# Optimization experiments

Measured on AMD Instinct MI355X. Metric: run time of the kernel, lower is better.

The kernel has to match this reference:

```python
import math
import jax, jax.numpy as jnp
from jax import lax


D_MODEL = 2048
BATCH = 4
SEQ = 4096
DEPTH = 4

GRID_W = 64
CTX_LEN = 256
BRANCH_WIDTH = D_MODEL // 2
N_BRANCH = 3
A_DH = 64
A_DV = 2 * A_DH
A_HEADS = BRANCH_WIDTH // A_DV
A_QK_WIDTH = A_HEADS * 2 * A_DH
A_SCALE = A_DH ** -0.5
A_Q_BLOCK = 128
ROPE_THETA = 10000.0
ROPE_PAIRS = A_DH // 4
LAMBDA_STD = 0.1
B_CHUNK = 128
B_GROUPS = 8
B_GDIM = BRANCH_WIDTH // B_GROUPS
C_WINDOWS = (2, 4, 8, 16)
C_GROUPS = len(C_WINDOWS)
C_GDIM = BRANCH_WIDTH // C_GROUPS
FFN_HIDDEN = ((8 * D_MODEL + 3 * 256 - 1) // (3 * 256)) * 256
ALPHA = (2 * DEPTH) ** 0.25
BETA = (8 * DEPTH) ** -0.25
LN_EPS = 1e-6
Q_OFF = 0
K_OFF = Q_OFF + A_QK_WIDTH
V_OFF = K_OFF + A_QK_WIDTH
V_END = V_OFF + BRANCH_WIDTH
BU_OFF = V_END
C_OFF = BU_OFF + 2 * BRANCH_WIDTH
G_OFF = C_OFF + BRANCH_WIDTH
IN_WIDTH = G_OFF + N_BRANCH * D_MODEL


f32 = jnp.float32


def norm_only(x):
    xf = x.astype(f32)
    mu = jnp.mean(xf, -1, keepdims=True)
    var = jnp.mean(jnp.square(xf - mu), -1, keepdims=True)
    return ((xf - mu) * lax.rsqrt(var + LN_EPS)).astype(x.dtype)


def layer_norm(x, g, b):
    xf = x.astype(f32)
    mu = jnp.mean(xf, -1, keepdims=True)
    var = jnp.mean(jnp.square(xf - mu), -1, keepdims=True)
    return ((xf - mu) * lax.rsqrt(var + LN_EPS) * g + b).astype(x.dtype)


def rms_norm(x, g):
    xf = x.astype(f32)
    return (xf * lax.rsqrt(jnp.mean(jnp.square(xf), -1, keepdims=True) + LN_EPS) * g).astype(x.dtype)


def adaln(cond, w, b, n_chunks):
    width = n_chunks * D_MODEL
    return jax.nn.silu(cond) @ w[:, :width] + b[:width]


def axial_rope_tables(row, col):
    inv = ROPE_THETA ** (-jnp.arange(ROPE_PAIRS, dtype=f32) / ROPE_PAIRS)
    ang = jnp.stack([row.astype(f32)[:, None] * inv, col.astype(f32)[:, None] * inv], axis=1)
    return jnp.cos(ang), jnp.sin(ang)


def apply_rope(x, cos, sin):
    xr = x.reshape(x.shape[:-1] + (2, 2, ROPE_PAIRS)).astype(f32)
    x1, x2 = xr[..., 0, :], xr[..., 1, :]
    cb, sb = cos[:, None, None], sin[:, None, None]
    out = jnp.stack([x1 * cb - x2 * sb, x1 * sb + x2 * cb], axis=-2)
    return out.reshape(x.shape).astype(x.dtype)


def heads_qk(z):
    return z.reshape(z.shape[0], z.shape[1], A_HEADS, 2, A_DH)


def heads_v(z):
    return z.reshape(z.shape[0], z.shape[1], A_HEADS, A_DV)


def diff_attention(q, k, v, lam):
    s = jnp.einsum('bqhmd,bkhmd->bhmqk', q, k).astype(f32) * A_SCALE
    p = jax.nn.softmax(s, axis=-1)
    a = (p[:, :, 0] - lam * p[:, :, 1]).astype(v.dtype)
    return jnp.einsum('bhqk,bkhd->bqhd', a, v)


def latent_diff_attention(q, k, v, lam):
    bsz, n, h, m, d = q.shape
    nblk = n // A_Q_BLOCK
    qb = jnp.moveaxis(q.reshape(bsz, nblk, A_Q_BLOCK, h, m, d), 1, 0)
    ob = lax.map(lambda blk: diff_attention(blk, k, v, lam), qb)
    return jnp.moveaxis(ob, 0, 1).reshape(bsz, n, h, v.shape[-1])


def diff_post(o, g, lam_init):
    o = rms_norm(o, g) * (1.0 - lam_init)
    return o.reshape(o.shape[0], o.shape[1], BRANCH_WIDTH)


def gmlp_branch(z_uv, ln_g, ln_b, w_s, b_s):
    z = jax.nn.gelu(z_uv, approximate=False)
    u, v = z[..., :BRANCH_WIDTH], z[..., BRANCH_WIDTH:]
    v = layer_norm(v, ln_g, ln_b)
    bsz, n, _ = v.shape
    v = v.reshape(bsz, n // B_CHUNK, B_CHUNK, B_GROUPS, B_GDIM)
    s = jnp.einsum('gij,bnjgc->bnigc', w_s, v) + b_s.T[:, :, None]
    return u * s.reshape(bsz, n, BRANCH_WIDTH)


def pool_branch(z, w_pool, scale):
    bsz, n, _ = z.shape
    zf = z.reshape(bsz, n, C_GROUPS, C_GDIM).astype(f32)
    cs = jnp.concatenate([jnp.zeros_like(zf[:, :1]), jnp.cumsum(zf, axis=1)], axis=1)
    t = jnp.arange(n)
    pooled = []
    for g, w in enumerate(C_WINDOWS):
        lo = jnp.clip(t - w // 2, 0, n)
        hi = jnp.clip(t - w // 2 + w, 0, n)
        cs_g = cs[:, :, g]
        pooled.append((cs_g[:, hi] - cs_g[:, lo]) / (hi - lo).astype(f32)[None, :, None])
    d = (jnp.stack(pooled, axis=2) - zf).astype(z.dtype)
    y = jnp.einsum('blgc,gcd->blgd', d, w_pool)
    return y.reshape(bsz, n, BRANCH_WIDTH) * scale


def merge_branches(z_gate, y_a, y_b, y_c, w_branch, w_out):
    bsz, n, _ = z_gate.shape
    ys = jnp.stack([y_a, y_b, y_c], axis=2)
    proj = jnp.einsum('blnw,nwd->blnd', ys, w_branch)
    gates = jax.nn.sigmoid(z_gate.reshape(bsz, n, N_BRANCH, D_MODEL))
    return jnp.sum(gates * proj, axis=2) @ w_out


def swiglu(h, w_gu, w_down):
    z = h @ w_gu
    return (jax.nn.silu(z[..., :FFN_HIDDEN]) * z[..., FFN_HIDDEN:]) @ w_down


def setup_inputs(seed: int = 0) -> dict:
    key = jax.random.key(seed)
    ks = jax.random.split(key, 24)

    def nrm(k, shape, scale):
        return jax.random.normal(k, shape, f32) * scale

    return {
        'x': nrm(ks[0], (BATCH, SEQ, D_MODEL), 1.0),
        'c': nrm(ks[1], (BATCH, D_MODEL), 1.0),
        'ctx': nrm(ks[2], (BATCH, CTX_LEN, D_MODEL), 1.0),
        'c_ctx': nrm(ks[3], (D_MODEL,), 1.0),
        'w_ada': nrm(ks[4], (DEPTH, D_MODEL, 6 * D_MODEL), 0.5 * D_MODEL ** -0.5),
        'b_ada': nrm(ks[5], (DEPTH, 6 * D_MODEL), 0.02),
        'w_in': nrm(ks[6], (DEPTH, D_MODEL, IN_WIDTH), D_MODEL ** -0.5),
        'lam_qk': nrm(ks[7], (DEPTH, 4, A_DH), LAMBDA_STD),
        'subln_g': 1.0 + nrm(ks[8], (DEPTH, A_DV), 0.1),
        'gmlp_ln_g': 1.0 + nrm(ks[9], (DEPTH, BRANCH_WIDTH), 0.1),
        'gmlp_ln_b': nrm(ks[10], (DEPTH, BRANCH_WIDTH), 0.02),
        'w_spatial': nrm(ks[11], (DEPTH, B_GROUPS, B_CHUNK, B_CHUNK), B_CHUNK ** -0.5),
        'b_spatial': 1.0 + nrm(ks[12], (DEPTH, B_GROUPS, B_CHUNK), 0.1),
        'w_pool': nrm(ks[13], (DEPTH, C_GROUPS, C_GDIM, C_GDIM), C_GDIM ** -0.5),
        'pool_scale': 1.0 + nrm(ks[14], (DEPTH, BRANCH_WIDTH), 0.1),
        'w_branch': nrm(ks[15], (DEPTH, N_BRANCH, BRANCH_WIDTH, D_MODEL), BRANCH_WIDTH ** -0.5),
        'w_out': nrm(ks[16], (DEPTH, D_MODEL, D_MODEL), BETA * D_MODEL ** -0.5),
        'ln1_g': 1.0 + nrm(ks[17], (DEPTH, D_MODEL), 0.1),
        'ln1_b': nrm(ks[18], (DEPTH, D_MODEL), 0.02),
        'w_gu': nrm(ks[19], (DEPTH, D_MODEL, 2 * FFN_HIDDEN), D_MODEL ** -0.5),
        'w_down': nrm(ks[20], (DEPTH, FFN_HIDDEN, D_MODEL), BETA * FFN_HIDDEN ** -0.5),
        'ln2_g': 1.0 + nrm(ks[21], (DEPTH, D_MODEL), 0.1),
        'ln2_b': nrm(ks[22], (DEPTH, D_MODEL), 0.02),
    }


def reference(x, c, ctx, c_ctx, w_ada, b_ada, w_in, lam_qk, subln_g, gmlp_ln_g, gmlp_ln_b,
              w_spatial, b_spatial, w_pool, pool_scale, w_branch, w_out, ln1_g, ln1_b,
              w_gu, w_down, ln2_g, ln2_b):
    n_lat = x.shape[1]
    rows = n_lat // GRID_W
    row = jnp.repeat(jnp.arange(rows), GRID_W)
    col = jnp.tile(jnp.arange(GRID_W), rows)
    cos, sin = axial_rope_tables(row, col)

    x = norm_only(x)
    ctx = norm_only(ctx)

    for l in range(DEPTH):
        last = l == DEPTH - 1
        lam_init = 0.8 - 0.6 * math.exp(-0.3 * l)
        lq = lam_qk[l].astype(f32)
        lam = jnp.exp(jnp.sum(lq[0] * lq[1])) - jnp.exp(jnp.sum(lq[2] * lq[3])) + lam_init

        sh_m, sc_m, g_m, sh_f, sc_f, g_f = jnp.split(adaln(c, w_ada[l], b_ada[l], 6)[:, None, :], 6, axis=-1)
        n_ctx_mod = 2 if last else 6
        mods_c = jnp.split(adaln(c_ctx, w_ada[l], b_ada[l], n_ctx_mod), n_ctx_mod, axis=-1)

        h = x * (1.0 + sc_m) + sh_m
        hc = ctx * (1.0 + mods_c[1]) + mods_c[0]
        z = h @ w_in[l]
        if last:
            zc_kv = hc @ w_in[l][:, K_OFF:V_END]
        else:
            zc = hc @ w_in[l]
            zc_kv = zc[..., K_OFF:V_END]
        k_c = heads_qk(zc_kv[..., :A_QK_WIDTH])
        v_c = heads_v(zc_kv[..., A_QK_WIDTH:])

        q = apply_rope(heads_qk(z[..., Q_OFF:K_OFF]), cos, sin)
        k = apply_rope(heads_qk(z[..., K_OFF:V_OFF]), cos, sin)
        v = heads_v(z[..., V_OFF:V_END])
        k_all = jnp.concatenate([k_c, k], axis=1)
        v_all = jnp.concatenate([v_c, v], axis=1)
        y_a = diff_post(latent_diff_attention(q, k_all, v_all, lam), subln_g[l], lam_init)
        y_b = gmlp_branch(z[..., BU_OFF:C_OFF], gmlp_ln_g[l], gmlp_ln_b[l], w_spatial[l], b_spatial[l])
        y_c = pool_branch(z[..., C_OFF:G_OFF], w_pool[l], pool_scale[l])
        out = merge_branches(z[..., G_OFF:], y_a, y_b, y_c, w_branch[l], w_out[l])
        x = layer_norm(ALPHA * x + g_m * out, ln1_g[l], ln1_b[l])

        hf = x * (1.0 + sc_f) + sh_f
        x = layer_norm(ALPHA * x + g_f * swiglu(hf, w_gu[l], w_down[l]), ln2_g[l], ln2_b[l])

        if not last:
            _, _, g_mc, sh_fc, sc_fc, g_fc = mods_c
            q_c = heads_qk(zc[..., Q_OFF:K_OFF])
            y_ac = diff_post(diff_attention(q_c, k_c, v_c, lam), subln_g[l], lam_init)
            y_bc = gmlp_branch(zc[..., BU_OFF:C_OFF], gmlp_ln_g[l], gmlp_ln_b[l], w_spatial[l], b_spatial[l])
            y_cc = pool_branch(zc[..., C_OFF:G_OFF], w_pool[l], pool_scale[l])
            out_c = merge_branches(zc[..., G_OFF:], y_ac, y_bc, y_cc, w_branch[l], w_out[l])
            ctx = layer_norm(ALPHA * ctx + g_mc * out_c, ln1_g[l], ln1_b[l])
            hfc = ctx * (1.0 + sc_fc) + sh_fc
            ctx = layer_norm(ALPHA * ctx + g_fc * swiglu(hfc, w_gu[l], w_down[l]), ln2_g[l], ln2_b[l])

    return x
```

## Files before the change

### kernel.hip

```cpp
#include <hip/hip_runtime.h>
#include <cstdio>
#include <cstdint>
#include <cmath>
namespace pg8 {
#define PG8_LAS __attribute__((address_space(3)))
typedef unsigned short bf16_t;
typedef short bf16x8 __attribute__((ext_vector_type(8)));
typedef float f32x4 __attribute__((ext_vector_type(4)));
typedef unsigned u32x4 __attribute__((ext_vector_type(4)));
constexpr int BM = 256, BK = 64, HALF = 128, HTB = HALF * BK * 2  , STAGE_BYTES = 8 * HTB, NXCD = 8, WGM = 8;

__host__ __device__ __forceinline__ int lds_byte(int r, int c) { const int st = (r >> 4) * 2 + (c >> 5), rr = r & 15, cc = c & 31, ob = rr * 64 + cc * 2; return st * 1024 + (ob ^ (((ob >> 9) & 1) << 5)); }
__host__ __device__ __forceinline__ void stage_rc(int b, int& R, int& C) { const int st = b / 1024, sb = b % 1024, swz = sb ^ (((sb >> 9) & 1) << 5); R = (st >> 1) * 16 + swz / 64; C = (st & 1) * 32 + (swz % 64) / 2; }
__host__ __device__ __forceinline__ int perm32(int rho) { const int n = rho >> 4, i = rho & 15; return 8 * (i >> 2) + 4 * n + (i & 3); }

struct Unit { int pm, pn, ka; };
struct Gemm { const bf16_t* A; const bf16_t* Bt; int M, N, K, lda, ldb; };

struct StaticOrder {
    int nM, nN, nwg, G, c;
    __host__ __device__ void init(int M, int N, int G_, int c_) { nM = M / BM; nN = N / BM; nwg = nM * nN; G = G_; c = c_; }
    __host__ __device__ bool next(int i, Unit& u) const {
        const long L = (long)i * G + c; if (L >= nwg) return false;
        int wgid = (int)L; { const int q = nwg / NXCD, r = nwg % NXCD, xcd = wgid % NXCD, off = wgid / NXCD; wgid = (xcd < r ? xcd * (q + 1) : r * (q + 1) + (xcd - r) * q) + off; }
        const int nig = WGM * nN, gid = wgid / nig, fm = gid * WGM, gsz = (nM - fm) < WGM ? (nM - fm) : WGM;
        u.pm = fm + ((wgid % nig) % gsz); u.pn = (wgid % nig) / gsz; u.ka = 0; return true;
    }
    __device__ __forceinline__ void a_ready(const Unit&) const {}
    __device__ __forceinline__ void done(const Unit&) const {}
};

struct SplitOrder {
    int nsplit, klen, G, c, pm0, ntile;
    __host__ __device__ void init(int pm0_, int ntile_, int nsplit_, int klen_, int G_, int c_) { pm0 = pm0_; ntile = ntile_; nsplit = nsplit_; klen = klen_; G = G_; c = c_; }
    __host__ __device__ bool next(int i, Unit& u) const { const int L = i * G + c; if (L >= ntile * nsplit) return false; const int tt = L / nsplit; u.pm = pm0 + (tt & 3); u.pn = tt >> 2; u.ka = (L - tt * nsplit) * klen; return true; }
    __device__ __forceinline__ void a_ready(const Unit&) const {}
    __device__ __forceinline__ void done(const Unit&) const {}
};
__device__ __forceinline__ unsigned cvt_pk_bf16(float lo, float hi) { unsigned r; asm volatile("v_cvt_pk_bf16_f32 %0, %1, %2" : "=v"(r) : "v"(lo), "v"(hi)); return r; }
typedef float f32x2 __attribute__((ext_vector_type(2)));
__device__ __forceinline__ f32x2 gelu_pk(f32x2 v) {
    const f32x2 av = __builtin_elementwise_abs(v), d = av * 0.2316418882f + 1.0f;
    f32x2 t; t.x = __builtin_amdgcn_rcpf(d.x); t.y = __builtin_amdgcn_rcpf(d.y);
    f32x2 q = t * 0.5307027145f + (-0.7265760135f); q = q * t + 0.7107068705f; q = q * t + (-0.142248368f); q = q * t + 0.127414796f; q = q * t;
    const f32x2 s = (v * v) * (-0.72134752044f);
    f32x2 e; e.x = __builtin_amdgcn_exp2f(s.x); e.y = __builtin_amdgcn_exp2f(s.y);
    const f32x2 m = v * (q * e), r = v - m;
    f32x2 o; o.x = v.x < 0.f ? m.x : r.x; o.y = v.y < 0.f ? m.y : r.y; return o;
}

typedef unsigned u32x2 __attribute__((ext_vector_type(2)));
__device__ __forceinline__ float bf_lo(unsigned w) { return __uint_as_float(w << 16); }
__device__ __forceinline__ float bf_hi(unsigned w) { return __uint_as_float(w & 0xffff0000u); }
__device__ __forceinline__ void store8_bf16(bf16_t* p, const f32x4 v0, const f32x4 v1) {
    u32x4 w; w.x = cvt_pk_bf16(v0[0], v0[1]); w.y = cvt_pk_bf16(v0[2], v0[3]); w.z = cvt_pk_bf16(v1[0], v1[1]); w.w = cvt_pk_bf16(v1[2], v1[3]); *(u32x4*)p = w;
}
__device__ __forceinline__ float sigmoid_f(float x) { return __builtin_amdgcn_rcpf(1.0f + __builtin_amdgcn_exp2f(x * -1.4426950408889634f)); }

struct EpiInProj {
    static constexpr bool PERM = true, AFTER_DRAIN = false; static constexpr int KSEG = 0;
    bf16_t* Z; const float* rope; float qscale; int ldc; int nlat; bf16_t* Kb; bf16_t* Vb;
    __device__ __forceinline__ void kseg(f32x4 (&)[2][2][4][2], const Unit&, int, int, int, int, int) const {}
    __device__ __forceinline__ void operator()(const f32x4 (&acc)[2][2][4][2], const Unit& u, int wr, int wc, int fr, int fq) const {
        const int pn = u.pn; const int row0 = u.pm * BM + wr * 64 + fr; const int col0 = pn * BM + wc * 32 + 8 * fq;
        if (pn < 8) {
            const float sc = pn < 4 ? qscale : 1.0f;
#pragma unroll
            for (int ai = 0; ai < 2; ++ai)
#pragma unroll
                for (int m = 0; m < 4; ++m) {
                    const int row = row0 + ai * HALF + m * 16; const int t = row & 4095; const int pos = (wc & 1) ? (t & 63) : (t >> 6);
                    f32x4 cs0 = *(const f32x4*)(rope + (pos * 16 + 4 * fq) * 2), cs1 = *(const f32x4*)(rope + (pos * 16 + 4 * fq) * 2 + 4);
                    if (row >= nlat) { cs0 = (f32x4){1.f, 0.f, 1.f, 0.f}; cs1 = cs0; }
                    bf16_t* rowp = Z + (size_t)row * ldc + col0;
                    if (pn >= 4) { const int bb = row < nlat ? (row >> 12) : ((row - nlat) >> 8), key = row < nlat ? 256 + (row & 4095) : ((row - nlat) & 255);
                        rowp = Kb + ((size_t)(bb * 8 + 2 * (pn - 4)) * 4352 + key) * 128 + wc * 32 + 8 * fq; }
#pragma unroll
                    for (int bj = 0; bj < 2; ++bj) {
                        const f32x4 a = acc[ai][bj][m][0], b = acc[ai][bj][m][1];
                        f32x4 o0, o1;
                        o0[0] = (a[0] * cs0[0] - a[1] * cs0[1]) * sc; o0[1] = (a[0] * cs0[1] + a[1] * cs0[0]) * sc;
                        o0[2] = (a[2] * cs0[2] - a[3] * cs0[3]) * sc; o0[3] = (a[2] * cs0[3] + a[3] * cs0[2]) * sc;
                        o1[0] = (b[0] * cs1[0] - b[1] * cs1[1]) * sc; o1[1] = (b[0] * cs1[1] + b[1] * cs1[0]) * sc;
                        o1[2] = (b[2] * cs1[2] - b[3] * cs1[3]) * sc; o1[3] = (b[2] * cs1[3] + b[3] * cs1[2]) * sc;
                        store8_bf16(rowp + (pn >= 4 ? (size_t)bj * 4352 * 128 : (size_t)bj * HALF), o0, o1);
                    }
                }
        } else if (pn < 12) {
#pragma unroll
            for (int ai = 0; ai < 2; ++ai)
#pragma unroll
                for (int m = 0; m < 4; ++m) { const int row = row0 + ai * HALF + m * 16; const int bb = row < nlat ? (row >> 12) : ((row - nlat) >> 8), key = row < nlat ? 256 + (row & 4095) : ((row - nlat) & 255);
                    bf16_t* rowp = Vb + ((size_t)(bb * 8 + 2 * (pn - 8)) * 4352 + key) * 128 + wc * 32 + 8 * fq;
#pragma unroll
                    for (int bj = 0; bj < 2; ++bj) store8_bf16(rowp + (size_t)bj * 4352 * 128, acc[ai][bj][m][0], acc[ai][bj][m][1]); }
        } else if (pn >= 20 && pn < 24) {
#pragma unroll
            for (int ai = 0; ai < 2; ++ai)
#pragma unroll
                for (int m = 0; m < 4; ++m) { bf16_t* rowp = Z + (size_t)(row0 + ai * HALF + m * 16) * ldc + col0;
#pragma unroll
                    for (int bj = 0; bj < 2; ++bj) store8_bf16(rowp + bj * HALF, acc[ai][bj][m][0], acc[ai][bj][m][1]); }
        } else if (pn < 20) {
#pragma unroll
            for (int ai = 0; ai < 2; ++ai)
#pragma unroll
                for (int m = 0; m < 4; ++m) { bf16_t* rowp = Z + (size_t)(row0 + ai * HALF + m * 16) * ldc + col0;
#pragma unroll
                    for (int bj = 0; bj < 2; ++bj) { const f32x4 v0 = acc[ai][bj][m][0], v1 = acc[ai][bj][m][1];
                        const f32x2 a = gelu_pk((f32x2){v0[0], v0[1]}), b = gelu_pk((f32x2){v0[2], v0[3]}), c = gelu_pk((f32x2){v1[0], v1[1]}), d = gelu_pk((f32x2){v1[2], v1[3]});
                        store8_bf16(rowp + bj * HALF, (f32x4){a.x, a.y, b.x, b.y}, (f32x4){c.x, c.y, d.x, d.y}); } }
        } else {
#pragma unroll
            for (int ai = 0; ai < 2; ++ai)
#pragma unroll
                for (int m = 0; m < 4; ++m) { bf16_t* rowp = Z + (size_t)(row0 + ai * HALF + m * 16) * ldc + col0;
#pragma unroll
// ... 458 lines not shown
        *(f32x4*)(F.mods + ((size_t)l * 5 + g) * INW + j) = sm; }
}
__device__ __forceinline__ void phase_a1(Frame& F) {
    const int gw = F.vcu * NWAVES + __builtin_amdgcn_readfirstlane(F.ltid() >> 6), NGW = F.G * NWAVES;
#pragma nounroll
    for (int l = 0; l < (TAILWORK ? 1 : DEPTH); ++l) ada_partial_layer(F, l, gw, NGW);
#pragma nounroll
    for (int l = 0; l < (TAILWORK ? 1 : DEPTH); ++l) cvt_layer(F, l, gw, NGW);
    for (int it = gw; it < (DEPTH * 8 * 128 * 128) / 512; it += NGW) { const size_t e = (size_t)it * 512 + (F.ltid() & 63) * 8;
        const f32x4 a = *(const f32x4*)(F.w_sp + e), b = *(const f32x4*)(F.w_sp + e + 4);
        v4u o; o.x = pk2(a[0], a[1]); o.y = pk2(a[2], a[3]); o.z = pk2(b[0], b[1]); o.w = pk2(b[2], b[3]); *(v4u*)(F.Wsp + e) = o; }
    if (gw == 0) {
        for (int e = (F.ltid() & 63); e < 1024; e += 64) { const int pos = e >> 4, pr = e & 15;
            const double ang = (double)pos * rope_inv(pr); const double twopi = 6.283185307179586476925286766559;
            const double kq = __builtin_rint(ang / twopi); const double rr = ang - kq * twopi; const double r2 = rr * rr;
            double sn = 1.0, cs = 1.0;
#pragma unroll
            for (int n = 14; n >= 1; --n) { sn = 1.0 - sn * r2 / (double)((2 * n) * (2 * n + 1)); cs = 1.0 - cs * r2 / (double)((2 * n - 1) * (2 * n)); }
            sn *= rr;
            F.rope[2 * e] = (float)cs; F.rope[2 * e + 1] = (float)sn; }
    }
}
__device__ __forceinline__ void phase_a2(Frame& F) {
#pragma nounroll
    for (int l = 0; l < (TAILWORK ? 1 : DEPTH); ++l) mods_reduce_layer(F, l); }
__device__ __forceinline__ void ln_row(const float* src, const bf16* tadd, const float* part, int npart, const float* gam, const float* bet, float* xo, float xs, bf16* ho, const float* sc, const float* sh, int lane) {
    f32x4 v[8]; float s = 0.f;
#pragma unroll
    for (int j = 0; j < 8; ++j) v[j] = *(const GAS f32x4*)(src + 4 * lane + 256 * j);
    if (tadd) {
#pragma unroll
        for (int j = 0; j < 8; ++j) { const v2u t2 = *(const GAS v2u*)(tadd + 4 * lane + 256 * j); v[j] += (f32x4){bflo(t2.x), bfhi(t2.x), bflo(t2.y), bfhi(t2.y)}; } }
    for (int p = 0; p < npart; ++p) {
#pragma unroll
        for (int j = 0; j < 8; ++j) v[j] += *(const GAS f32x4*)(part + (size_t)p * 1024 * D + 4 * lane + 256 * j); }
#pragma unroll
    for (int j = 0; j < 8; ++j) s += (v[j][0] + v[j][1]) + (v[j][2] + v[j][3]);
    const float mean = wave_sum(s) * (1.f / D); float s2 = 0.f;
#pragma unroll
    for (int j = 0; j < 8; ++j) { v[j] = v[j] - mean; s2 += (v[j][0] * v[j][0] + v[j][1] * v[j][1]) + (v[j][2] * v[j][2] + v[j][3] * v[j][3]); }
    const float rstd = 1.0f / sqrtf(wave_sum(s2) * (1.f / D) + LN_EPS);
#pragma unroll
    for (int j = 0; j < 8; ++j) { const int col = 4 * lane + 256 * j; f32x4 xn = v[j] * rstd;
        if (gam) xn = xn * *(const f32x4*)(gam + col) + *(const f32x4*)(bet + col);
        if (xo) *(GAS f32x4*)(xo + col) = xn * xs;
        if (ho) { const f32x4 hv = xn * (1.0f + *(const f32x4*)(sc + col)) + *(const f32x4*)(sh + col); v2u o; o.x = pk2(hv[0], hv[1]); o.y = pk2(hv[2], hv[3]); *(GAS v2u*)(ho + col) = o; } }
}
__device__ __forceinline__ int row_group(int row) { return row < MLAT ? (row >> 12) : 4; }
__device__ __forceinline__ void phase_a3(Frame& F) {
    const int gw = F.vcu * NWAVES + __builtin_amdgcn_readfirstlane(F.ltid() >> 6), NGW = F.G * NWAVES;
    for (int row = gw; row < MTOT; row += NGW) { const float* src = row < MLAT ? F.x + (size_t)row * D : F.ctx + (size_t)(row - MLAT) * D; const float* md = F.mods + (size_t)row_group(row) * INW;
        ln_row(src, nullptr, nullptr, 0, nullptr, nullptr, F.X + (size_t)row * D, ALPHA, F.HA + (size_t)row * D, md + D, md, (F.ltid() & 63)); }
}
__device__ __forceinline__ void phase_ln(Frame& F, const float* gam, const float* bet, int nrows, bool to_out, bool want_h, int lm, int moff, int nsplit) {
    const int gw = F.vcu * NWAVES + __builtin_amdgcn_readfirstlane(F.ltid() >> 6), NGW = F.G * NWAVES;
    for (int row = gw; row < nrows; row += NGW) { const float* md = F.mods + ((size_t)lm * 5 + row_group(row)) * INW + moff;
        ln_row(F.X + (size_t)row * D, row < MLAT ? F.Y + (size_t)row * D : nullptr, (const float*)(F.Z + (size_t)100 * MiB) + (size_t)(row - MLAT) * D, row >= MLAT ? nsplit : 0, gam, bet, to_out ? F.out + (size_t)row * D : F.X + (size_t)row * D, to_out ? 1.0f : ALPHA, want_h ? F.HA + (size_t)row * D : nullptr, md + D, md, (F.ltid() & 63)); }
}

constexpr int AT_KB = 0, AT_VB = 32768, AT_TILE = 16384, AT_XB = 65536;
__device__ __forceinline__ s16x4 vtr(const LAS unsigned char* p) { typedef short v4i16_t __attribute__((ext_vector_type(4))); return __builtin_bit_cast(s16x4, __builtin_amdgcn_ds_read_tr16_b64_v4i16((LAS v4i16_t*)p)); }
__device__ __forceinline__ float max3f(float a, float b, float c) { float r; asm("v_max3_f32 %0, %1, %2, %3" : "=v"(r) : "v"(a), "v"(b), "v"(c)); return r; }
__device__ __forceinline__ void glds16(const void* gsrc, unsigned lds_dst) { unsigned keep;
    asm volatile("s_mov_b32 %0, m0\n\ts_mov_b32 m0, %2\n\ts_nop 0\n\tglobal_load_lds_dwordx4 %1, off\n\ts_mov_b32 m0, %0" : "=&s"(keep) : "v"(gsrc), "s"(lds_dst) : "memory"); }
#define AT_WAITV(n) asm volatile("s_waitcnt vmcnt(" #n ")" ::: "memory")
#define AT_BAR() asm volatile("s_waitcnt lgkmcnt(0)\n\ts_barrier" ::: "memory")
__device__ __forceinline__ void attn_unit(Frame& F, int b, int h, int qb, bool ctxq, float lam, float oscale, const float* subg) {
    int lane_ = (F.ltid() & 63); asm volatile("" : "+v"(lane_));
    const int lane = lane_, wid = __builtin_amdgcn_readfirstlane(F.ltid() >> 6), r32 = lane & 31, hi = lane >> 5, m = wid >> 2, qg = wid & 3; const bool lead = wid < 4;
    const bf16* Z = F.Z;
    const int qrow = (ctxq ? MLAT + b * CTXL : b * SEQ) + qb * 128 + qg * 32 + r32;
    bf16x8 qf[4];
#pragma unroll
    for (int d0 = 0; d0 < 4; ++d0) qf[d0] = *(const GAS bf16x8*)(Z + (size_t)qrow * INW + Q_OFF + h * 128 + m * 64 + d0 * 16 + hi * 8);
    const int NT = ctxq ? 4 : 68;
    const bf16* Kbh = F.KB + (size_t)(b * 8 + h) * 4352 * 128; const bf16* Vbh = F.VB + (size_t)(b * 8 + h) * 4352 * 128;
    const unsigned lds0 = (unsigned)(size_t)F.lds;
    const int prow = 8 * wid + (lane >> 4), ppos = lane & 15;
    const unsigned koff0 = (unsigned)(prow * 128 + ((ppos ^ (prow & 15)) * 8)), koff1 = (unsigned)((prow + 4) * 128 + ((ppos ^ ((prow + 4) & 15)) * 8));
    const unsigned voff0 = (unsigned)(prow * 128 + ((ppos ^ (4 * (prow & 3))) * 8)), voff1 = voff0 + 4 * 128;
    const unsigned kdst = (unsigned)__builtin_amdgcn_readfirstlane((int)(lds0 + AT_KB + wid * 2048)), vdst = (unsigned)__builtin_amdgcn_readfirstlane((int)(lds0 + AT_VB + wid * 2048));
#define AT_DMAK(t, bufo) do { const bf16* tb_ = Kbh + (size_t)(t) * 8192; glds16(tb_ + koff0, kdst + (bufo)); glds16(tb_ + koff1, kdst + (bufo) + 1024); } while (0)
#define AT_DMAV(t, bufo) do { const bf16* tb_ = Vbh + (size_t)(t) * 8192; glds16(tb_ + voff0, vdst + (bufo)); glds16(tb_ + voff1, vdst + (bufo) + 1024); } while (0)
    f32x16 o[4];
#pragma unroll
    for (int db = 0; db < 4; ++db)
#pragma unroll
        for (int r = 0; r < 16; ++r) o[db][r] = 0.f;
    float mref = 0.f, lsum = 0.f;
    f32x16 negm;
#pragma unroll
    for (int r = 0; r < 16; ++r) negm[r] = 0.f;
    const unsigned kaddr0 = AT_KB + r32 * 256 + (((8 * m + hi) ^ (r32 & 15)) << 4);
    const int a4 = (lane & 15) >> 2, cc = 2 * ((lane >> 4) & 1) + ((lane & 3) >> 1);
    const unsigned vaddr0 = AT_VB + (4 * hi + a4) * 256 + ((4 * a4 + cc) << 4) + 8 * (lane & 1);
    __syncthreads();
    AT_DMAK(0, 0); AT_DMAV(0, 0);
    AT_WAITV(2); AT_BAR();
    if (!lead) { if (NT > 1) { AT_DMAK(1, AT_TILE); AT_WAITV(2); } else AT_WAITV(0); AT_BAR(); }
    for (int t = 0; t < NT; ++t) {
        const unsigned bo = (t & 1) ? AT_TILE : 0; const bool more = (t + 1 < NT);
        if (more) { if (lead) AT_DMAK(t + 1, bo ^ AT_TILE); else AT_DMAV(t + 1, bo ^ AT_TILE); }
        unsigned kb_ = kaddr0 + bo, vb_ = vaddr0 + bo; asm volatile("" : "+v"(kb_), "+v"(vb_));
        f32x16 p0, p1;
        { bf16x8 kf[4][2];
#pragma unroll
          for (int d0 = 0; d0 < 4; ++d0) { const unsigned ka = kb_ ^ (unsigned)((2 * d0) << 4); kf[d0][0] = *(const LAS bf16x8*)(F.lds + ka); kf[d0][1] = *(const LAS bf16x8*)(F.lds + ka + 32 * 256); }
          __builtin_amdgcn_sched_barrier(0);
          p0 = __builtin_amdgcn_mfma_f32_32x32x16_bf16(kf[0][0], qf[0], negm, 0, 0, 0);
#pragma unroll
// ... 160 lines not shown
      float sum[8] = {0.f, 0.f, 0.f, 0.f, 0.f, 0.f, 0.f, 0.f};
#pragma unroll
      for (int k = 0; k < W; ++k) { const v4u a = rw[k]; sum[0] += bflo(a.x); sum[1] += bfhi(a.x); sum[2] += bflo(a.y); sum[3] += bfhi(a.y); sum[4] += bflo(a.z); sum[5] += bfhi(a.z); sum[6] += bflo(a.w); sum[7] += bfhi(a.w); }
#pragma unroll
      for (int i = 0; i < 8; ++i) { const int p = p0 + i; const int lo = p - HW < 0 ? 0 : p - HW; const int hi = p - HW + W > seqlen ? seqlen : p - HW + W; const float inv = 1.0f / (float)(hi - lo);
          const v4u zz = rw[i + HW];
          v4u o; o.x = pk2(sum[0] * inv - bflo(zz.x), sum[1] * inv - bfhi(zz.x)); o.y = pk2(sum[2] * inv - bflo(zz.y), sum[3] * inv - bfhi(zz.y));
          o.z = pk2(sum[4] * inv - bflo(zz.z), sum[5] * inv - bfhi(zz.z)); o.w = pk2(sum[6] * inv - bflo(zz.w), sum[7] * inv - bfhi(zz.w));
          *(LAS v4u*)(dt + (tg * 8 + i) * PL_DP + ch * 16) = o;
          if (i < 7) { const v4u a = rw[i + W], b = rw[i];
              sum[0] += bflo(a.x) - bflo(b.x); sum[1] += bfhi(a.x) - bfhi(b.x); sum[2] += bflo(a.y) - bflo(b.y); sum[3] += bfhi(a.y) - bfhi(b.y);
              sum[4] += bflo(a.z) - bflo(b.z); sum[5] += bfhi(a.z) - bfhi(b.z); sum[6] += bflo(a.w) - bflo(b.w); sum[7] += bfhi(a.w) - bfhi(b.w); } } }
    __syncthreads();
    { f32x4 acc[2][8];
#pragma unroll
      for (int a = 0; a < 2; ++a)
#pragma unroll
          for (int tt = 0; tt < 8; ++tt) acc[a][tt] = (f32x4){0.f, 0.f, 0.f, 0.f};
#pragma unroll
      for (int ks = 0; ks < 8; ++ks) {
#pragma unroll
          for (int tt = 0; tt < 8; ++tt) { const bf16x8 bfr = *(const LAS bf16x8*)(dt + (tt * 16 + fr) * PL_DP + (ks * 32 + fq * 8) * 2);
              acc[0][tt] = __builtin_amdgcn_mfma_f32_16x16x32_bf16(wa[ks][0], bfr, acc[0][tt], 0, 0, 0); acc[1][tt] = __builtin_amdgcn_mfma_f32_16x16x32_bf16(wa[ks][1], bfr, acc[1][tt], 0, 0, 0); } }
      const float* ps = F.pool_scale + (size_t)l * BW + GI * 256;
#pragma unroll
      for (int a = 0; a < 2; ++a) { const int dd = wid * 32 + a * 16 + 4 * fq; const f32x4 sc = *(const f32x4*)(ps + dd);
#pragma unroll
          for (int tt = 0; tt < 8; ++tt) { const f32x4 v = acc[a][tt] * sc; v2u wv; wv.x = cvtpk(v[0], v[1]); wv.y = cvtpk(v[2], v[3]);
              *(GAS v2u*)(F.Y + (size_t)(row0 + tt * 16 + fr) * YW + 2 * BW + GI * 256 + dd) = wv; } } }
}
__device__ __forceinline__ void pool_dispatch(Frame& F, int row0, int g, int l) {
    if (g == 0) pool_unit<0>(F, row0, l); else if (g == 1) pool_unit<1>(F, row0, l); else if (g == 2) pool_unit<2>(F, row0, l); else pool_unit<3>(F, row0, l);
}

#ifndef MIXM
#define MIXM 7
#endif
__device__ __forceinline__ void phase_mixers(Frame& F, int l, float lam_init) {
    const bool last = (l == DEPTH - 1);
    float d01 = 0.f, d23 = 0.f; const float* lq = F.lam_qk + (size_t)l * 256;
    for (int i = 0; i < 64; ++i) { d01 += lq[i] * lq[64 + i]; d23 += lq[128 + i] * lq[192 + i]; }
    const float lam = __expf(d01) - __expf(d23) + lam_init; const float oscale = 1.0f - lam_init;
    const float* subg = F.subln_g + (size_t)l * 128;
#ifndef REP_ATT
#define REP_ATT 1
#endif
#ifndef REP_GP
#define REP_GP 1
#endif
#pragma nounroll
    for (int i = 0; i < 5 * REP_ATT; ++i) { const int uid = F.vcu + F.G * (i % 5);
        if (!(MIXM & 1)) continue;
        if (uid < 1024) attn_unit(F, uid >> 8, (uid >> 5) & 7, uid & 31, false, lam, oscale, subg);
        else if (!last && uid < 1088) attn_unit(F, (uid - 1024) >> 4, ((uid - 1024) >> 1) & 7, uid & 1, true, lam, oscale, subg); }
    const int nchunk = last ? MLAT / 128 : MTOT / 128;
#pragma nounroll
    for (int rgp = 0; rgp < REP_GP; ++rgp) {
    if (MIXM & 2) for (int cidx = F.G - 1 - F.vcu; cidx < nchunk; cidx += F.G) gmlp_unit(F, cidx * 128, l);
    if (MIXM & 4) { const int nfree = F.G - nchunk, npool = nchunk * 4;
        if (nfree > 0 && F.G == 256) {
            if (F.vcu < nfree) { for (int k = 0; k < 4; ++k) { const int u = F.vcu * 4 + k; if (u < npool) pool_dispatch(F, (u >> 2) * 128, u & 3, l); } }
            else { for (int u = nfree * 4 + (F.vcu - nfree); u < npool; u += nchunk) pool_dispatch(F, (u >> 2) * 128, u & 3, l); }
        } else { for (int u = F.vcu; u < npool; u += F.G) pool_dispatch(F, (u >> 2) * 128, u & 3, l); } }
    }
    __syncthreads();
}

#ifndef MK_ONE_LAUNCH
#define MK_ONE_LAUNCH 1
#endif
constexpr int NPHASE = 3 + 8 * DEPTH;
struct Args { const float* in[23]; float* out; unsigned char* ws; int ph_lo, ph_hi; float lam_init[4]; };
__global__ void __launch_bounds__(NWAVES * 64, 2) fwd(Args args) {
    extern __shared__ __attribute__((aligned(16))) unsigned char lds[];
    Frame F;
    F.lds = (LAS unsigned char*)lds;
    F.MISC = (volatile LAS unsigned*)(F.lds + MISC_OFF);
    F.G = gridDim.x; { const int bx = blockIdx.x; F.bx = bx; F.vcu = (F.G % 8 == 0) ? (bx % 8) * (F.G / 8) + bx / 8 : bx; }
    unsigned char* ws = args.ws;
    F.ctl = (gu32*)(ws + WS_CTL);
    frame_ptrs(F);
    for (int u = F.ltid(); u < (LDS_BYTES - LDSCTL_OFF) / 4; u += NWAVES * 64) ((LAS unsigned*)(F.lds + LDSCTL_OFF))[u] = 0u;
    __syncthreads();
#if MK_ONE_LAUNCH
    constexpr int lo = 0, hi = NPHASE; constexpr bool use_bar = true;
#else
    const int lo = args.ph_lo, hi = args.ph_hi;
    const bool use_bar = (hi - lo) > 1;
#endif
    XcdBarrier bar; bar.bar = (unsigned*)(F.ctl + CW_BAR); bar.x = 0; bar.st = nullptr;
    if (use_bar) bar = xcd_barrier_post((unsigned*)(F.ctl + CW_BAR), F.MISC + 8);
#ifndef PHM
#define PHM 0xFFFF
#endif
#define IN(k) (lo <= (k) && (k) < hi)
#define KIND(b) ((PHM >> (b)) & 1)
#ifndef REP_MASK
#define REP_MASK 0
#endif
#define NREP(b) (((REP_MASK >> (b)) & 1) ? 2 : 1)
#define BARRIER() do { XcdBarrier b_ = bar; asm volatile("" : "+s"(b_.x)); xcd_barrier(b_); } while (0)
#define SEAM(k) do { if (IN(k) && IN((k) + 1)) BARRIER(); } while (0)

    if (KIND(0) && IN(0)) { for (int rep = 0; rep < NREP(0); ++rep) { frame_ptrs(F); phase_a1(F); if (rep + 1 < NREP(0)) BARRIER(); } } SEAM(0);
    if (KIND(1) && IN(1)) { frame_ptrs(F); phase_a2(F); } SEAM(1);
    if (KIND(2) && IN(2)) { frame_ptrs(F); phase_a3(F); } SEAM(2);

#pragma nounroll
    for (int l = 0; l < DEPTH; ++l) {
        const int pb = 3 + 8 * l; const bool last = (l == DEPTH - 1);
        { int g_ = F.G, v_ = F.vcu, b_ = F.bx; asm volatile("" : "+s"(g_), "+s"(v_), "+s"(b_)); F.G = g_; F.vcu = v_; F.bx = b_; }
        const int Mrows = last ? MLAT : MTOT;
        if (KIND(3) && IN(pb + 0)) for (int rep = 0; rep < NREP(3); ++rep) { if (rep) BARRIER(); frame_ptrs(F);
            pg8::Gemm g{F.HA, F.Win + (size_t)l * INW * D, MTOT, INW, D, D, D}; pg8::StaticOrder S; S.init(MTOT, INW, F.G, F.bx);
            pg8::EpiInProj E{F.Z, F.rope, QSCALE, INW, MLAT, F.KB, F.VB};
            pg8::gemm_phase<pg8::EpiInProj, pg8::StaticOrder, true, true>(F.lds + RING_OFF, g, S, E);
        }
        SEAM(pb + 0);
        if (KIND(4) && IN(pb + 1)) for (int rep = 0; rep < NREP(4); ++rep) { if (rep) BARRIER(); frame_ptrs(F); phase_mixers(F, l, args.lam_init[l]); }
        SEAM(pb + 1);
        if (KIND(5) && IN(pb + 2)) for (int rep = 0; rep < NREP(5); ++rep) { if (rep) BARRIER(); frame_ptrs(F);
            pg8::Gemm g{F.Y, F.Wbr + (size_t)l * D * YW, Mrows, D, YW, YW, YW}; pg8::StaticOrder S; S.init(Mrows, D, F.G, F.bx);
            pg8::EpiGate E{F.Z + G_OFF, INW, F.MG, D};
            pg8::gemm_phase<pg8::EpiGate, pg8::StaticOrder, true, true>(F.lds + RING_OFF, g, S, E);
        }
        SEAM(pb + 2);
        if (KIND(6) && IN(pb + 3)) for (int rep = 0; rep < NREP(6); ++rep) { if (rep) BARRIER(); frame_ptrs(F);
            void* tw = rep ? (void*)(F.Z + (size_t)134 * MiB) : (void*)F.Y;
            { pg8::Gemm g{F.MG, F.Wout + (size_t)l * D * D, MLAT, D, D, D, D}; pg8::StaticOrder S; S.init(MLAT, D, F.G, F.bx);
              pg8::EpiResidT<false> E{F.mods + (size_t)l * 5 * INW + 2 * D, INW, tw, D, 1, MLAT};
              pg8::gemm_phase<pg8::EpiResidT<false>, pg8::StaticOrder, true, true>(F.lds + RING_OFF, g, S, E); }
            if (!last) { pg8::Gemm g{F.MG, F.Wout + (size_t)l * D * D, MTOT, D, 256, D, D}; pg8::SplitOrder S; S.init(MLAT / 256, 32, 8, 256, F.G, F.bx);
              pg8::EpiResidT<true> E{F.mods + (size_t)l * 5 * INW + 2 * D, INW, rep ? (void*)(F.Z + (size_t)170 * MiB) : (void*)(F.Z + (size_t)100 * MiB), D, 256, MLAT};
              pg8::gemm_phase<pg8::EpiResidT<true>, pg8::SplitOrder, true, true>(F.lds + RING_OFF, g, S, E); }
            if (TAILWORK && !last && F.bx >= 32 && rep == 0) ada_partial_layer(F, l + 1, (F.bx - 32) * NWAVES + __builtin_amdgcn_readfirstlane(F.ltid() >> 6), (F.G - 32) * NWAVES);
        }
        SEAM(pb + 3);
        if (KIND(7) && IN(pb + 4)) { frame_ptrs(F); phase_ln(F, F.ln1_g + (size_t)l * D, F.ln1_b + (size_t)l * D, Mrows, false, true, l, 3 * D, last ? 0 : 8); if (TAILWORK && !last) mods_reduce_layer(F, l + 1); }
        SEAM(pb + 4);
        if (KIND(8) && IN(pb + 5)) for (int rep = 0; rep < NREP(8); ++rep) { if (rep) BARRIER(); frame_ptrs(F);
            pg8::Gemm g{F.HA, F.Wgu + (size_t)l * 2 * FFH * D, Mrows, 2 * FFH, D, D, D}; pg8::StaticOrder S; S.init(Mrows, 2 * FFH, F.G, F.bx);
            pg8::EpiSwiglu E{F.Z, FFH};
            pg8::gemm_phase<pg8::EpiSwiglu, pg8::StaticOrder, true, true>(F.lds + RING_OFF, g, S, E);
        }
        SEAM(pb + 5);
        if (KIND(9) && IN(pb + 6)) for (int rep = 0; rep < NREP(9); ++rep) { if (rep) BARRIER(); frame_ptrs(F);
            void* tw = rep ? (void*)(F.Z + (size_t)134 * MiB) : (void*)F.Y;
            { pg8::Gemm g{F.Z, F.Wdn + (size_t)l * D * FFH, MLAT, D, FFH, FFH, FFH}; pg8::StaticOrder S; S.init(MLAT, D, F.G, F.bx);
              pg8::EpiResidT<false> E{F.mods + (size_t)l * 5 * INW + 5 * D, INW, tw, D, 1, MLAT};
              pg8::gemm_phase<pg8::EpiResidT<false>, pg8::StaticOrder, true, true>(F.lds + RING_OFF, g, S, E); }
            if (!last) { pg8::Gemm g{F.Z, F.Wdn + (size_t)l * D * FFH, MTOT, D, FFH / 4, FFH, FFH}; pg8::SplitOrder S; S.init(MLAT / 256, 32, 4, FFH / 4, F.G, F.bx);
              pg8::EpiResidT<true> E{F.mods + (size_t)l * 5 * INW + 5 * D, INW, rep ? (void*)(F.Z + (size_t)170 * MiB) : (void*)(F.Z + (size_t)100 * MiB), D, FFH / 4, MLAT};
              pg8::gemm_phase<pg8::EpiResidT<true>, pg8::SplitOrder, true, true>(F.lds + RING_OFF, g, S, E); }
            if (TAILWORK && !last && F.bx >= 32 && rep == 0) { __syncthreads(); cvt_layer(F, l + 1, (F.bx - 32) * NWAVES + __builtin_amdgcn_readfirstlane(F.ltid() >> 6), (F.G - 32) * NWAVES); }
        }
        SEAM(pb + 6);
        if (KIND(7) && IN(pb + 7)) { frame_ptrs(F); phase_ln(F, F.ln2_g + (size_t)l * D, F.ln2_b + (size_t)l * D, Mrows, last, !last, last ? l : l + 1, 0, last ? 0 : 4); }
        if (!last) SEAM(pb + 7);
    }
#undef IN
#undef SEAM
}

extern "C" void kernel_launch(void* const* d_in, const int* in_sizes, int n_in, void* d_out, int out_size, void* d_ws, size_t ws_size, hipStream_t stream) {
    static int grid = 0;
    if (grid == 0) {
        if (n_in != 23 || in_sizes[0] != MLAT * D || out_size != MLAT * D || ws_size < WS_END) {
            fprintf(stderr, "kernel_launch: unexpected shapes / workspace (n_in %d, in0 %d, out %d, ws %zu, need %zu); nothing launched\n", n_in, n_in > 0 ? in_sizes[0] : -1, out_size, ws_size, (size_t)WS_END); grid = -1; return; }
        int dev = 0, cus = 0, per_cu = 0;
        if (hipGetDevice(&dev) != hipSuccess || hipDeviceGetAttribute(&cus, hipDeviceAttributeMultiprocessorCount, dev) != hipSuccess) { grid = -1; return; }
        if (hipFuncSetAttribute((const void*)fwd, hipFuncAttributeMaxDynamicSharedMemorySize, LDS_BYTES) != hipSuccess) { fprintf(stderr, "kernel_launch: hipFuncSetAttribute failed\n"); grid = -1; return; }
        if (hipOccupancyMaxActiveBlocksPerMultiprocessor(&per_cu, (const void*)fwd, NWAVES * 64, LDS_BYTES) != hipSuccess || per_cu < 1) fprintf(stderr, "kernel_launch: occupancy query reports %d\n", per_cu);
        (void)hipGetLastError();
        grid = cus;
    }
    if (grid < 0) return;
    if (hipMemsetAsync((char*)d_ws + WS_CTL, 0, CTL_ZERO_BYTES, stream) != hipSuccess) return;
    Args a{};
    for (int i = 0; i < 23; ++i) a.in[i] = (const float*)d_in[i];
    a.out = (float*)d_out; a.ws = (unsigned char*)d_ws;
    for (int l = 0; l < DEPTH; ++l) a.lam_init[l] = (float)(0.8 - 0.6 * exp(-0.3 * (double)l));
#if MK_ONE_LAUNCH
    a.ph_lo = 0; a.ph_hi = NPHASE;
    hipLaunchKernelGGL(fwd, dim3(grid), dim3(NWAVES * 64), LDS_BYTES, stream, a);
#else
    for (int p = 0; p < NPHASE; ++p) { a.ph_lo = p; a.ph_hi = p + 1; hipLaunchKernelGGL(fwd, dim3(grid), dim3(NWAVES * 64), LDS_BYTES, stream, a); }
#endif
}
```

Baseline: 12.23 ms.

## Prefetch next LayerNorm row and add tail-work placement and profiling knobs

Rewrites phase_ln so each wave loads the X and Y data for its next latent row while it finishes normalising the current one, hiding global-load latency in the LayerNorm phases. It splits the latent and context row paths and inlines the residual add. It also adds an alternative placement, TAILWORK==2, that moves adaLN and convert tail work into the attention loop. Several probe knobs are added as well (dry epilogue, stagger sleeps, repeated barriers, ALIGN_BIG), all off by default. The prefetch raises register pressure, and the LN path now always applies gamma and beta.

New measurement: 12.23 ms. Within noise of the previous version (-0.0%).

```diff
diff --git a/kernel.hip b/kernel.hip
--- a/kernel.hip
+++ b/kernel.hip
@@ -59,10 +59,20 @@
 
 struct EpiInProj {
     static constexpr bool PERM = true, AFTER_DRAIN = false; static constexpr int KSEG = 0;
-    bf16_t* Z; const float* rope; float qscale; int ldc; int nlat; bf16_t* Kb; bf16_t* Vb;
+    bf16_t* Z; const float* rope; float qscale; int ldc; int nlat; bf16_t* Kb; bf16_t* Vb; int dry;
     __device__ __forceinline__ void kseg(f32x4 (&)[2][2][4][2], const Unit&, int, int, int, int, int) const {}
     __device__ __forceinline__ void operator()(const f32x4 (&acc)[2][2][4][2], const Unit& u, int wr, int wc, int fr, int fq) const {
         const int pn = u.pn; const int row0 = u.pm * BM + wr * 64 + fr; const int col0 = pn * BM + wc * 32 + 8 * fq;
+        if (dry) { float s_ = 0.f;
+#pragma unroll
+            for (int a_ = 0; a_ < 2; ++a_)
+#pragma unroll
+                for (int b_ = 0; b_ < 2; ++b_)
+#pragma unroll
+                    for (int m_ = 0; m_ < 4; ++m_)
+#pragma unroll
+                        for (int n_ = 0; n_ < 2; ++n_) s_ += acc[a_][b_][m_][n_][0];
+            if (s_ != s_) Z[0] = 0; return; }
         if (pn < 8) {
             const float sc = pn < 4 ? qscale : 1.0f;
 #pragma unroll
@@ -627,10 +637,40 @@
     for (int row = gw; row < MTOT; row += NGW) { const float* src = row < MLAT ? F.x + (size_t)row * D : F.ctx + (size_t)(row - MLAT) * D; const float* md = F.mods + (size_t)row_group(row) * INW;
         ln_row(src, nullptr, nullptr, 0, nullptr, nullptr, F.X + (size_t)row * D, ALPHA, F.HA + (size_t)row * D, md + D, md, (F.ltid() & 63)); }
 }
-__device__ __forceinline__ void phase_ln(Frame& F, const float* gam, const float* bet, int nrows, bool to_out, bool want_h, int lm, int moff, int nsplit) {
-    const int gw = F.vcu * NWAVES + __builtin_amdgcn_readfirstlane(F.ltid() >> 6), NGW = F.G * NWAVES;
-    for (int row = gw; row < nrows; row += NGW) { const float* md = F.mods + ((size_t)lm * 5 + row_group(row)) * INW + moff;
-        ln_row(F.X + (size_t)row * D, row < MLAT ? F.Y + (size_t)row * D : nullptr, (const float*)(F.Z + (size_t)100 * MiB) + (size_t)(row - MLAT) * D, row >= MLAT ? nsplit : 0, gam, bet, to_out ? F.out + (size_t)row * D : F.X + (size_t)row * D, to_out ? 1.0f : ALPHA, want_h ? F.HA + (size_t)row * D : nullptr, md + D, md, (F.ltid() & 63)); }
+__device__ __forceinline__ void ln_finish(f32x4 (&v)[8], const float* gam, const float* bet, float* xo, float xs, bf16* ho, const float* sc, const float* sh, int lane) {
+    float s = 0.f;
+#pragma unroll
+    for (int j = 0; j < 8; ++j) s += (v[j][0] + v[j][1]) + (v[j][2] + v[j][3]);
+    const float mean = wave_sum(s) * (1.f / D); float s2 = 0.f;
+#pragma unroll
+    for (int j = 0; j < 8; ++j) { v[j] = v[j] - mean; s2 += (v[j][0] * v[j][0] + v[j][1] * v[j][1]) + (v[j][2] * v[j][2] + v[j][3] * v[j][3]); }
+    const float rstd = 1.0f / sqrtf(wave_sum(s2) * (1.f / D) + LN_EPS);
+#pragma unroll
+    for (int j = 0; j < 8; ++j) { const int col = 4 * lane + 256 * j; f32x4 xn = v[j] * rstd;
+        xn = xn * *(const f32x4*)(gam + col) + *(const f32x4*)(bet + col);
+        if (xo) *(GAS f32x4*)(xo + col) = xn * xs;
+        if (ho) { const f32x4 hv = xn * (1.0f + *(const f32x4*)(sc + col)) + *(const f32x4*)(sh + col); v2u o; o.x = pk2(hv[0], hv[1]); o.y = pk2(hv[2], hv[3]); *(GAS v2u*)(ho + col) = o; } }
+}
+__device__ __forceinline__ void phase_ln(Frame& F, const float* gam, const float* bet, int nrows, bool to_out, bool want_h, int lm, int moff, int nsplit, bool dry = false) {
+    const int gw = F.vcu * NWAVES + __builtin_amdgcn_readfirstlane(F.ltid() >> 6), NGW = F.G * NWAVES; const int lane = F.ltid() & 63;
+    f32x4 xa[8]; v2u ta[8];
+    int row = gw;
+    if (row < MLAT) {
+#pragma unroll
+        for (int j = 0; j < 8; ++j) { xa[j] = *(const GAS f32x4*)(F.X + (size_t)row * D + 4 * lane + 256 * j); ta[j] = *(const GAS v2u*)(F.Y + (size_t)row * D + 4 * lane + 256 * j); } }
+    for (; row < MLAT; row += NGW) {
+        f32x4 v[8];
+#pragma unroll
+        for (int j = 0; j < 8; ++j) v[j] = xa[j] + (f32x4){bflo(ta[j].x), bfhi(ta[j].x), bflo(ta[j].y), bfhi(ta[j].y)};
+        const int nx = row + NGW;
+        if (nx < MLAT) {
+#pragma unroll
+            for (int j = 0; j < 8; ++j) { xa[j] = *(const GAS f32x4*)(F.X + (size_t)nx * D + 4 * lane + 256 * j); ta[j] = *(const GAS v2u*)(F.Y + (size_t)nx * D + 4 * lane + 256 * j); } }
+        const float* md = F.mods + ((size_t)lm * 5 + (row >> 12)) * INW + moff;
+        ln_finish(v, gam, bet, dry ? (float*)(F.Z + (size_t)134 * MiB) + (size_t)row * D : (to_out ? F.out + (size_t)row * D : F.X + (size_t)row * D), to_out ? 1.0f : ALPHA, want_h ? (dry ? F.MG : F.HA) + (size_t)row * D : nullptr, md + D, md, lane);
+    }
+    for (; row < nrows; row += NGW) { const float* md = F.mods + ((size_t)lm * 5 + 4) * INW + moff;
+        ln_row(F.X + (size_t)row * D, nullptr, (const float*)(F.Z + (size_t)100 * MiB) + (size_t)(row - MLAT) * D, nsplit, gam, bet, dry ? (float*)(F.Z + (size_t)134 * MiB) + (size_t)row * D : (to_out ? F.out + (size_t)row * D : F.X + (size_t)row * D), to_out ? 1.0f : ALPHA, want_h ? (dry ? F.MG : F.HA) + (size_t)row * D : nullptr, md + D, md, lane); }
 }
 
 constexpr int AT_KB = 0, AT_VB = 32768, AT_TILE = 16384, AT_XB = 65536;
@@ -897,7 +937,8 @@
     for (int i = 0; i < 5 * REP_ATT; ++i) { const int uid = F.vcu + F.G * (i % 5);
         if (!(MIXM & 1)) continue;
         if (uid < 1024) attn_unit(F, uid >> 8, (uid >> 5) & 7, uid & 31, false, lam, oscale, subg);
-        else if (!last && uid < 1088) attn_unit(F, (uid - 1024) >> 4, ((uid - 1024) >> 1) & 7, uid & 1, true, lam, oscale, subg); }
+        else if (!last && uid < 1088) attn_unit(F, (uid - 1024) >> 4, ((uid - 1024) >> 1) & 7, uid & 1, true, lam, oscale, subg);
+        if (TAILWORK == 2 && !last && i == (F.vcu & 3)) { __syncthreads(); const int gw_ = F.vcu * NWAVES + __builtin_amdgcn_readfirstlane(F.ltid() >> 6); ada_partial_layer(F, l + 1, gw_, F.G * NWAVES); cvt_layer(F, l + 1, gw_, F.G * NWAVES); } }
     const int nchunk = last ? MLAT / 128 : MTOT / 128;
 #pragma nounroll
     for (int rgp = 0; rgp < REP_GP; ++rgp) {
@@ -911,6 +952,13 @@
     __syncthreads();
 }
 
+#ifndef ALIGN_BIG
+#define ALIGN_BIG true
+#endif
+#ifndef STAGGER
+#define STAGGER 0
+#endif
+__device__ __forceinline__ void phase_stagger(int slot) { if (STAGGER) for (int i = 0; i < slot * 3; ++i) __builtin_amdgcn_s_sleep(8); }
 #ifndef MK_ONE_LAUNCH
 #define MK_ONE_LAUNCH 1
 #endif
@@ -945,7 +993,13 @@
 #endif
 #define NREP(b) (((REP_MASK >> (b)) & 1) ? 2 : 1)
 #define BARRIER() do { XcdBarrier b_ = bar; asm volatile("" : "+s"(b_.x)); xcd_barrier(b_); } while (0)
-#define SEAM(k) do { if (IN(k) && IN((k) + 1)) BARRIER(); } while (0)
+#ifndef DRY_EPI
+#define DRY_EPI 0
+#endif
+#ifndef BAR_REP
+#define BAR_REP 1
+#endif
+#define SEAM(k) do { if (IN(k) && IN((k) + 1)) { for (int br_ = 0; br_ < BAR_REP; ++br_) BARRIER(); } } while (0)
 
     if (KIND(0) && IN(0)) { for (int rep = 0; rep < NREP(0); ++rep) { frame_ptrs(F); phase_a1(F); if (rep + 1 < NREP(0)) BARRIER(); } } SEAM(0);
     if (KIND(1) && IN(1)) { frame_ptrs(F); phase_a2(F); } SEAM(1);
@@ -958,8 +1012,9 @@
         const int Mrows = last ? MLAT : MTOT;
         if (KIND(3) && IN(pb + 0)) for (int rep = 0; rep < NREP(3); ++rep) { if (rep) BARRIER(); frame_ptrs(F);
             pg8::Gemm g{F.HA, F.Win + (size_t)l * INW * D, MTOT, INW, D, D, D}; pg8::StaticOrder S; S.init(MTOT, INW, F.G, F.bx);
-            pg8::EpiInProj E{F.Z, F.rope, QSCALE, INW, MLAT, F.KB, F.VB};
-            pg8::gemm_phase<pg8::EpiInProj, pg8::StaticOrder, true, true>(F.lds + RING_OFF, g, S, E);
+            pg8::EpiInProj E{F.Z, F.rope, QSCALE, INW, MLAT, F.KB, F.VB, (rep && DRY_EPI) ? 1 : 0};
+            phase_stagger((F.bx >> 3) & 7);
+            pg8::gemm_phase<pg8::EpiInProj, pg8::StaticOrder, ALIGN_BIG, true>(F.lds + RING_OFF, g, S, E);
         }
         SEAM(pb + 0);
         if (KIND(4) && IN(pb + 1)) for (int rep = 0; rep < NREP(4); ++rep) { if (rep) BARRIER(); frame_ptrs(F); phase_mixers(F, l, args.lam_init[l]); }
@@ -978,15 +1033,17 @@
             if (!last) { pg8::Gemm g{F.MG, F.Wout + (size_t)l * D * D, MTOT, D, 256, D, D}; pg8::SplitOrder S; S.init(MLAT / 256, 32, 8, 256, F.G, F.bx);
               pg8::EpiResidT<true> E{F.mods + (size_t)l * 5 * INW + 2 * D, INW, rep ? (void*)(F.Z + (size_t)170 * MiB) : (void*)(F.Z + (size_t)100 * MiB), D, 256, MLAT};
               pg8::gemm_phase<pg8::EpiResidT<true>, pg8::SplitOrder, true, true>(F.lds + RING_OFF, g, S, E); }
-            if (TAILWORK && !last && F.bx >= 32 && rep == 0) ada_partial_layer(F, l + 1, (F.bx - 32) * NWAVES + __builtin_amdgcn_readfirstlane(F.ltid() >> 6), (F.G - 32) * NWAVES);
+            if (TAILWORK == 1 && !last && F.bx >= 32 && rep == 0) ada_partial_layer(F, l + 1, (F.bx - 32) * NWAVES + __builtin_amdgcn_readfirstlane(F.ltid() >> 6), (F.G - 32) * NWAVES);
         }
         SEAM(pb + 3);
-        if (KIND(7) && IN(pb + 4)) { frame_ptrs(F); phase_ln(F, F.ln1_g + (size_t)l * D, F.ln1_b + (size_t)l * D, Mrows, false, true, l, 3 * D, last ? 0 : 8); if (TAILWORK && !last) mods_reduce_layer(F, l + 1); }
+        if (KIND(7) && IN(pb + 4)) { frame_ptrs(F); if (NREP(7) > 1) { phase_ln(F, F.ln1_g + (size_t)l * D, F.ln1_b + (size_t)l * D, Mrows, false, true, l, 3 * D, last ? 0 : 8, true); BARRIER(); frame_ptrs(F); }
+            phase_ln(F, F.ln1_g + (size_t)l * D, F.ln1_b + (size_t)l * D, Mrows, false, true, l, 3 * D, last ? 0 : 8); if (TAILWORK && !last) mods_reduce_layer(F, l + 1); }
         SEAM(pb + 4);
         if (KIND(8) && IN(pb + 5)) for (int rep = 0; rep < NREP(8); ++rep) { if (rep) BARRIER(); frame_ptrs(F);
             pg8::Gemm g{F.HA, F.Wgu + (size_t)l * 2 * FFH * D, Mrows, 2 * FFH, D, D, D}; pg8::StaticOrder S; S.init(Mrows, 2 * FFH, F.G, F.bx);
             pg8::EpiSwiglu E{F.Z, FFH};
-            pg8::gemm_phase<pg8::EpiSwiglu, pg8::StaticOrder, true, true>(F.lds + RING_OFF, g, S, E);
+            phase_stagger((F.bx >> 3) & 7);
+            pg8::gemm_phase<pg8::EpiSwiglu, pg8::StaticOrder, ALIGN_BIG, true>(F.lds + RING_OFF, g, S, E);
         }
         SEAM(pb + 5);
         if (KIND(9) && IN(pb + 6)) for (int rep = 0; rep < NREP(9); ++rep) { if (rep) BARRIER(); frame_ptrs(F);
@@ -997,7 +1054,7 @@
             if (!last) { pg8::Gemm g{F.Z, F.Wdn + (size_t)l * D * FFH, MTOT, D, FFH / 4, FFH, FFH}; pg8::SplitOrder S; S.init(MLAT / 256, 32, 4, FFH / 4, F.G, F.bx);
               pg8::EpiResidT<true> E{F.mods + (size_t)l * 5 * INW + 5 * D, INW, rep ? (void*)(F.Z + (size_t)170 * MiB) : (void*)(F.Z + (size_t)100 * MiB), D, FFH / 4, MLAT};
               pg8::gemm_phase<pg8::EpiResidT<true>, pg8::SplitOrder, true, true>(F.lds + RING_OFF, g, S, E); }
-            if (TAILWORK && !last && F.bx >= 32 && rep == 0) { __syncthreads(); cvt_layer(F, l + 1, (F.bx - 32) * NWAVES + __builtin_amdgcn_readfirstlane(F.ltid() >> 6), (F.G - 32) * NWAVES); }
+            if (TAILWORK == 1 && !last && F.bx >= 32 && rep == 0) { __syncthreads(); cvt_layer(F, l + 1, (F.bx - 32) * NWAVES + __builtin_amdgcn_readfirstlane(F.ltid() >> 6), (F.G - 32) * NWAVES); }
         }
         SEAM(pb + 6);
         if (KIND(7) && IN(pb + 7)) { frame_ptrs(F); phase_ln(F, F.ln2_g + (size_t)l * D, F.ln2_b + (size_t)l * D, Mrows, last, !last, last ? l : l + 1, 0, last ? 0 : 4); }
```
